# Kernel tuning notes

Hardware: AMD Instinct MI355X
Metric: run time of the kernel (lower is better)

Reference implementation:

```python
import math
import jax, jax.numpy as jnp
from jax import lax

D_MODEL = 1024
BATCH = 4
SEQ = 4096
DEPTH = 2

CHUNK = 64
EPS = 1e-6
D_MIX = D_MODEL
CONV_K = 4

SSD_HEADS = 8
SSD_HEAD_DIM = 64
SSD_DIM = SSD_HEADS * SSD_HEAD_DIM
SSD_GROUPS = 2
SSD_STATE = 128
SSD_CONV_DIM = SSD_DIM + 2 * SSD_GROUPS * SSD_STATE

ATT_HEADS = 4
ATT_KV_HEADS = 2
ATT_HEAD_DIM = 64
ATT_DIM = ATT_HEADS * ATT_HEAD_DIM
ATT_KV_DIM = ATT_KV_HEADS * ATT_HEAD_DIM
WINDOW = 128
WIN_CHUNKS = WINDOW // CHUNK

GDN_HEADS = 4
GDN_HEAD_K = 64
GDN_HEAD_V = 64
GDN_KDIM = GDN_HEADS * GDN_HEAD_K
GDN_DIM = GDN_HEADS * GDN_HEAD_V
GDN_CONV_DIM = 2 * GDN_KDIM + GDN_DIM

FF = ((8 * D_MODEL // 3 + 255) // 256) * 256

IN_SIZES = (ATT_DIM, ATT_KV_DIM, ATT_KV_DIM,
            SSD_DIM, SSD_CONV_DIM, SSD_HEADS,
            GDN_CONV_DIM, GDN_DIM, GDN_HEADS, GDN_HEADS)
IN_COLS = sum(IN_SIZES)


def _offsets(sizes):
    out, acc = [], 0
    for s in sizes[:-1]:
        acc += s
        out.append(acc)
    return out


def rmsnorm(x, w):
    xf = x.astype(jnp.float32)
    y = xf * lax.rsqrt(jnp.mean(xf * xf, axis=-1, keepdims=True) + EPS)
    return (y * w.astype(jnp.float32)).astype(x.dtype)


def l2norm(x):
    return x * lax.rsqrt(jnp.sum(x * x, axis=-1, keepdims=True) + EPS)


def causal_dwconv(x, w, b=None):
    k = w.shape[0]
    t = x.shape[1]
    xp = jnp.pad(x, ((0, 0), (k - 1, 0), (0, 0)))
    y = xp[:, 0:t] * w[0]
    for i in range(1, k):
        y = y + xp[:, i:i + t] * w[i]
    if b is not None:
        y = y + b
    return y


def alibi_slopes(n):
    return 2.0 ** (-8.0 * jnp.arange(1, n + 1, dtype=jnp.float32) / n)


def lower_exp_diff(cs):
    n = cs.shape[-1]
    tril = jnp.tril(jnp.ones((n, n), dtype=bool))
    diff = cs[..., :, None] - cs[..., None, :]
    return jnp.where(tril, jnp.exp(jnp.where(tril, diff, 0.0)), 0.0)


def swa_sink_alibi(q, k, v, sinks):
    bsz, t = q.shape[0], q.shape[1]
    nc = t // CHUNK
    grp = ATT_HEADS // ATT_KV_HEADS
    band = (WIN_CHUNKS + 1) * CHUNK
    qc = q.reshape(bsz, nc, CHUNK, ATT_KV_HEADS, grp, ATT_HEAD_DIM)
    padw = ((0, 0), (WIN_CHUNKS * CHUNK, 0), (0, 0))
    kp = jnp.pad(k, padw).reshape(bsz, nc + WIN_CHUNKS, CHUNK, ATT_KV_HEADS, ATT_HEAD_DIM)
    vp = jnp.pad(v, padw).reshape(bsz, nc + WIN_CHUNKS, CHUNK, ATT_KV_HEADS, ATT_HEAD_DIM)
    kb = jnp.concatenate([kp[:, j:j + nc] for j in range(WIN_CHUNKS + 1)], axis=2)
    vb = jnp.concatenate([vp[:, j:j + nc] for j in range(WIN_CHUNKS + 1)], axis=2)
    s = jnp.einsum('bcikgd,bcjkd->bckgij', qc, kb).astype(jnp.float32) * (ATT_HEAD_DIM ** -0.5)
    qi = jnp.arange(CHUNK)[:, None]
    kj = jnp.arange(band)[None, :]
    dist = jnp.abs(qi + WIN_CHUNKS * CHUNK - kj).astype(jnp.float32)
    slopes = alibi_slopes(ATT_HEADS).reshape(ATT_KV_HEADS, grp)
    s = s - slopes[:, :, None, None] * dist
    key_chunk = jnp.arange(nc)[:, None] - WIN_CHUNKS + (jnp.arange(band) // CHUNK)[None, :]
    valid = key_chunk >= 0
    s = jnp.where(valid[None, :, None, None, None, :], s, -jnp.inf)
    sink = jnp.broadcast_to(sinks.astype(jnp.float32).reshape(1, 1, ATT_KV_HEADS, grp, 1, 1),
                            s.shape[:-1] + (1,))
    p = jax.nn.softmax(jnp.concatenate([s, sink], axis=-1), axis=-1)[..., :band]
    o = jnp.einsum('bckgij,bcjkd->bcikgd', p.astype(v.dtype), vb)
    return o.reshape(bsz, t, ATT_DIM)


def ssd_mixer(z, xbc, dt, conv_w, conv_b, dt_bias, a_log, d_skip, norm_w):
    bsz, t = xbc.shape[0], xbc.shape[1]
    nc = t // CHUNK
    hpg = SSD_HEADS // SSD_GROUPS
    xbc = jax.nn.silu(causal_dwconv(xbc, conv_w, conv_b)).astype(jnp.float32)
    xs, bm, cm = jnp.split(xbc, [SSD_DIM, SSD_DIM + SSD_GROUPS * SSD_STATE], axis=-1)
    xs = xs.reshape(bsz, t, SSD_HEADS, SSD_HEAD_DIM)
    bm = jnp.repeat(bm.reshape(bsz, t, SSD_GROUPS, SSD_STATE), hpg, axis=2)
    cm = jnp.repeat(cm.reshape(bsz, t, SSD_GROUPS, SSD_STATE), hpg, axis=2)
    dt = jax.nn.softplus(dt.astype(jnp.float32) + dt_bias.astype(jnp.float32))
    a = -jnp.exp(a_log.astype(jnp.float32))
    xc = (xs * dt[..., None]).reshape(bsz, nc, CHUNK, SSD_HEADS, SSD_HEAD_DIM)
    bc = bm.reshape(bsz, nc, CHUNK, SSD_HEADS, SSD_STATE)
    cc = cm.reshape(bsz, nc, CHUNK, SSD_HEADS, SSD_STATE)
    da = (dt * a).reshape(bsz, nc, CHUNK, SSD_HEADS).transpose(0, 3, 1, 2)
    a_cs = jnp.cumsum(da, axis=-1)
    lmat = lower_exp_diff(a_cs)
    scores = jnp.einsum('bclhn,bcshn->bhcls', cc, bc) * lmat
    y_diag = jnp.einsum('bhcls,bcshp->bclhp', scores, xc)
    decay_states = jnp.exp(a_cs[..., -1:] - a_cs)
    chunk_states = jnp.einsum('bclhn,bhcl,bclhp->bchpn', bc, decay_states, xc)
    chunk_decay = jnp.exp(a_cs[..., -1])

    def step(state, inp):
        new, dec = inp
        return state * dec[..., None, None] + new, state

    init = jnp.zeros((bsz, SSD_HEADS, SSD_HEAD_DIM, SSD_STATE), jnp.float32)
    _, prev = lax.scan(step, init, (chunk_states.transpose(1, 0, 2, 3, 4),
                                    chunk_decay.transpose(2, 0, 1)))
    prev = prev.transpose(1, 0, 2, 3, 4)
    y_off = jnp.einsum('bclhn,bchpn,bhcl->bclhp', cc, prev, jnp.exp(a_cs))
    y = (y_diag + y_off).reshape(bsz, t, SSD_HEADS, SSD_HEAD_DIM) + xs * d_skip.astype(jnp.float32)[:, None]
    g = y.reshape(bsz, t, SSD_DIM) * jax.nn.silu(z.astype(jnp.float32))
    g = g.reshape(bsz, t, SSD_GROUPS, SSD_DIM // SSD_GROUPS)
    g = g * lax.rsqrt(jnp.mean(g * g, axis=-1, keepdims=True) + EPS)
    return (g.reshape(bsz, t, SSD_DIM) * norm_w.astype(jnp.float32)).astype(z.dtype)


def gdn_mixer(qkv, z, b, a, conv_w, dt_bias, a_log, norm_w):
    bsz, t = qkv.shape[0], qkv.shape[1]
    nc = t // CHUNK
    qkv = jax.nn.silu(causal_dwconv(qkv, conv_w)).astype(jnp.float32)
    q, k, v = jnp.split(qkv, [GDN_KDIM, 2 * GDN_KDIM], axis=-1)
    q = l2norm(q.reshape(bsz, t, GDN_HEADS, GDN_HEAD_K)) * (GDN_HEAD_K ** -0.5)
    k = l2norm(k.reshape(bsz, t, GDN_HEADS, GDN_HEAD_K))
    v = v.reshape(bsz, t, GDN_HEADS, GDN_HEAD_V)
    beta = jax.nn.sigmoid(b.astype(jnp.float32))
    g = -jnp.exp(a_log.astype(jnp.float32)) * jax.nn.softplus(a.astype(jnp.float32) + dt_bias.astype(jnp.float32))

    def chunks(u):
        return u.reshape(bsz, nc, CHUNK, GDN_HEADS, u.shape[-1]).transpose(0, 3, 1, 2, 4)

    qc, kc, vc = chunks(q), chunks(k), chunks(v)
    betac = beta.reshape(bsz, nc, CHUNK, GDN_HEADS).transpose(0, 3, 1, 2)
    gc = jnp.cumsum(g.reshape(bsz, nc, CHUNK, GDN_HEADS).transpose(0, 3, 1, 2), axis=-1)
    decay = lower_exp_diff(gc)
    kbeta = kc * betac[..., None]
    strict = jnp.tril(jnp.einsum('bhcid,bhcjd->bhcij', kbeta, kc) * decay, -1)
    rhs = jnp.concatenate([vc * betac[..., None], kbeta * jnp.exp(gc)[..., None]], axis=-1)
    sol = lax.linalg.triangular_solve(strict, rhs, left_side=True, lower=True, unit_diagonal=True)
    u, w = jnp.split(sol, [GDN_HEAD_V], axis=-1)
    qk = jnp.einsum('bhcid,bhcjd->bhcij', qc, kc) * decay

    def step(state, inp):
        q_i, k_i, u_i, w_i, qk_i, g_i = inp
        v_new = u_i - jnp.einsum('bhld,bhde->bhle', w_i, state)
        o = (jnp.einsum('bhld,bhde->bhle', q_i * jnp.exp(g_i)[..., None], state)
             + jnp.einsum('bhls,bhse->bhle', qk_i, v_new))
        g_last = g_i[..., -1]
        state = (state * jnp.exp(g_last)[..., None, None]
                 + jnp.einsum('bhld,bhle->bhde', k_i * jnp.exp(g_last[..., None] - g_i)[..., None], v_new))
        return state, o

    xs = tuple(jnp.moveaxis(u_, 2, 0) for u_ in (qc, kc, u, w, qk, gc))
    init = jnp.zeros((bsz, GDN_HEADS, GDN_HEAD_K, GDN_HEAD_V), jnp.float32)
    _, o = lax.scan(step, init, xs)
    o = o.transpose(1, 0, 3, 2, 4).reshape(bsz, t, GDN_HEADS, GDN_HEAD_V)
    o = o * lax.rsqrt(jnp.mean(o * o, axis=-1, keepdims=True) + EPS) * norm_w.astype(jnp.float32)
    o = o * jax.nn.silu(z.astype(jnp.float32).reshape(bsz, t, GDN_HEADS, GDN_HEAD_V))
    return o.reshape(bsz, t, GDN_DIM).astype(z.dtype)


def setup_inputs(seed: int = 0) -> dict:
    key = jax.random.key(seed)
    ks = jax.random.split(key, 24)
    L = DEPTH

    def nrm(k, shape, scale):
        return jax.random.normal(k, shape, jnp.float32) * scale

    def gain(k, shape):
        return 1.0 + 0.05 * jax.random.normal(k, shape, jnp.float32)

    def dt_bias_init(k, shape):
        u = jax.random.uniform(k, shape, jnp.float32, math.log(1e-3), math.log(1e-1))
        dtv = jnp.exp(u)
        return dtv + jnp.log(-jnp.expm1(-dtv))

    def a_log_init(k, shape):
        return jnp.log(jax.random.uniform(k, shape, jnp.float32, 1.0, 16.0))

    return {
        "x": nrm(ks[0], (BATCH, SEQ, D_MODEL), 1.0),
        "pre_mix_norm": gain(ks[1], (L, D_MODEL)),
        "post_mix_norm": gain(ks[2], (L, D_MODEL)),
        "pre_ffn_norm": gain(ks[3], (L, D_MODEL)),
        "post_ffn_norm": gain(ks[4], (L, D_MODEL)),
        "w_in": nrm(ks[5], (L, D_MODEL, IN_COLS), D_MODEL ** -0.5),
        "w_out": nrm(ks[6], (L, D_MIX, D_MODEL), D_MIX ** -0.5),
        "attn_sinks": nrm(ks[7], (L, ATT_HEADS), 0.5),
        "ssd_conv_w": nrm(ks[8], (L, CONV_K, SSD_CONV_DIM), CONV_K ** -0.5),
        "ssd_conv_b": nrm(ks[9], (L, SSD_CONV_DIM), 0.01),
        "ssd_dt_bias": dt_bias_init(ks[10], (L, SSD_HEADS)),
        "ssd_A_log": a_log_init(ks[11], (L, SSD_HEADS)),
        "ssd_D": 1.0 + 0.1 * jax.random.normal(ks[12], (L, SSD_HEADS), jnp.float32),
        "ssd_norm_w": gain(ks[13], (L, SSD_DIM)),
        "gdn_conv_w": nrm(ks[14], (L, CONV_K, GDN_CONV_DIM), CONV_K ** -0.5),
        "gdn_dt_bias": dt_bias_init(ks[15], (L, GDN_HEADS)),
        "gdn_A_log": a_log_init(ks[16], (L, GDN_HEADS)),
        "gdn_norm_w": gain(ks[17], (L, GDN_HEAD_V)),
        "ffn_w_gate": nrm(ks[18], (L, D_MODEL, FF), D_MODEL ** -0.5),
        "ffn_w_up": nrm(ks[19], (L, D_MODEL, FF), D_MODEL ** -0.5),
        "ffn_w_down": nrm(ks[20], (L, FF, D_MODEL), FF ** -0.5),
    }


def reference(x, pre_mix_norm, post_mix_norm, pre_ffn_norm, post_ffn_norm, w_in, w_out,
              attn_sinks, ssd_conv_w, ssd_conv_b, ssd_dt_bias, ssd_A_log, ssd_D, ssd_norm_w,
              gdn_conv_w, gdn_dt_bias, gdn_A_log, gdn_norm_w, ffn_w_gate, ffn_w_up, ffn_w_down):
    offs = _offsets(IN_SIZES)
# ... rest of the reference not shown
```

## Files before the change

kernel.hip:

```cpp
#include <hip/hip_runtime.h>
#include <hip/hip_cooperative_groups.h>
#include <cstdio>
#include <cstdint>
namespace cg = cooperative_groups;
namespace pg8 {
#define PG8_LAS __attribute__((address_space(3)))
typedef unsigned short bf16_t;
typedef short bf16x8 __attribute__((ext_vector_type(8)));
typedef float f32x4 __attribute__((ext_vector_type(4)));
typedef unsigned u32x4 __attribute__((ext_vector_type(4)));
constexpr int BM = 256, BK = 64, HALF = 128, HTB = HALF * BK * 2  , STAGE_BYTES = 8 * HTB, NXCD = 8, WGM = 8;

__host__ __device__ __forceinline__ int lds_byte(int r, int c) { const int st = (r >> 4) * 2 + (c >> 5), rr = r & 15, cc = c & 31, ob = rr * 64 + cc * 2; return st * 1024 + (ob ^ (((ob >> 9) & 1) << 5)); }
__host__ __device__ __forceinline__ void stage_rc(int b, int& R, int& C) { const int st = b / 1024, sb = b % 1024, swz = sb ^ (((sb >> 9) & 1) << 5); R = (st >> 1) * 16 + swz / 64; C = (st & 1) * 32 + (swz % 64) / 2; }
__host__ __device__ __forceinline__ int perm32(int rho) { const int n = rho >> 4, i = rho & 15; return 8 * (i >> 2) + 4 * n + (i & 3); }

struct Unit { int pm, pn; };
struct Gemm { const bf16_t* A; const bf16_t* Bt; int M, N, K; };

struct StaticOrder {
    int nM, nN, nwg, G, c;
    __host__ __device__ void init(int M, int N, int G_, int c_) { nM = M / BM; nN = N / BM; nwg = nM * nN; G = G_; c = c_; }
    __host__ __device__ bool next(int i, Unit& u) const {
        const long L = (long)i * G + c; if (L >= nwg) return false;
// ... 168 lines not shown
#undef PG8_MMA
#undef PG8_WAIT_V
#undef PG8_WAIT_L
#undef PG8_BAR
#undef PG8_SCHED
}
}
constexpr int BATCH = 4, SEQ = 4096, DM = 1024, NCH = 64, CH = 64, MTOK = BATCH * SEQ, DEPTH = 2;
constexpr int NPROJ = 3072, IN_COLS = 3088, FF = 2816;
constexpr float EPS = 1e-6f;
constexpr size_t MiB = 1u << 20;
constexpr size_t WS_SMALL = 1 * MiB, WS_ACS = 2 * MiB, WS_CDEC = 2 * MiB + 512 * 1024, WS_EGL = 2 * MiB + 768 * 1024;
constexpr size_t WS_WIN = 3 * MiB, WS_WOUT = 9 * MiB, WS_WGU = 11 * MiB, WS_WDN = 22 * MiB;
constexpr size_t WS_XN = 28 * MiB;
constexpr size_t WS_GU = 28 * MiB, WS_GW = 36 * MiB, WS_GQE = 44 * MiB, WS_GQK = 52 * MiB, WS_GKDT = 244 * MiB;
constexpr size_t WS_PROJ = 60 * MiB, WS_H = 60 * MiB;
constexpr size_t WS_MIX = 156 * MiB;
constexpr size_t WS_STATES = 188 * MiB, WS_YPART = 220 * MiB, WS_CCONV = 236 * MiB, WS_TMP = 188 * MiB;
constexpr size_t WS_END = 252 * MiB;
constexpr int LDS_BYTES = 147456;
#ifndef REP_C
#define REP_C 1
#endif
#ifndef RG_CONV
#define RG_CONV 1
#endif
#ifndef RG_KK
#define RG_KK 1
#endif
#ifndef RG_SOLVE
#define RG_SOLVE 1
#endif
#ifndef REP_C1
#define REP_C1 1
#endif
#ifndef REP_C2
#define REP_C2 1
#endif
#ifndef REP_D
#define REP_D 1
#endif
#ifndef REP_E
#define REP_E 1
#endif

#define LAS __attribute__((address_space(3)))
// ... 56 lines not shown
DEV void convert_weights(const Params& p, int l, LAS unsigned char* lds, int gw, int NGW, int wave, int lane) {
    LAS float* scr = (LAS float*)(lds + wave * 8448);
    const float* win = p.w_in + (size_t)l * DM * IN_COLS; const float* wout = p.w_out + (size_t)l * DM * DM;
    const float* wg = p.w_gate + (size_t)l * DM * FF; const float* wu = p.w_up + (size_t)l * DM * FF; const float* wd = p.w_down + (size_t)l * FF * DM;
    bf16* WIN = (bf16*)(p.ws + WS_WIN); bf16* WOUT = (bf16*)(p.ws + WS_WOUT); bf16* WGU = (bf16*)(p.ws + WS_WGU); bf16* WDN = (bf16*)(p.ws + WS_WDN);
    constexpr int I_IN = 16 * 96, I_OUT = 16 * 32, I_G = 16 * 88, I_D = 44 * 32;
    constexpr int NIT = I_IN + I_OUT + 2 * I_G + I_D;
    for (int it = gw; it < NIT; it += NGW) {
        int r = it;
        if (r < I_IN) { const int kb = r / 96, nb = r % 96;
            if (nb < 64) tr_item(win, IN_COLS, 0, WIN, DM, 0, 1, scr, kb, nb, lane); else tr_item(win, IN_COLS, 2056, WIN, DM, 2048, 1, scr, kb, nb - 64, lane);
            continue; } r -= I_IN;
        if (r < I_OUT) { tr_item(wout, DM, 0, WOUT, DM, 0, 1, scr, r / 32, r % 32, lane); continue; } r -= I_OUT;
        if (r < I_G) { tr_item(wg, FF, 0, WGU, DM, 0, 2, scr, r / 88, r % 88, lane); continue; } r -= I_G;
        if (r < I_G) { tr_item(wu, FF, 0, WGU, DM, 1, 2, scr, r / 88, r % 88, lane); continue; } r -= I_G;
        tr_item(wd, DM, 0, WDN, FF, 0, 1, scr, r / 32, r % 32, lane);
    }
}
DEV void stage_small(const Params& p, int l, LAS float* wsT, int tid) {
    const float* win = p.w_in + (size_t)l * DM * IN_COLS;
    for (int idx = tid; idx < 16 * DM; idx += 512) { const int k = idx >> 4, c = idx & 15; const int sc = c < 8 ? 2048 + c : 3072 + c; wsT[c * DM + k] = win[(size_t)k * IN_COLS + sc]; }
}
template <int MODE>
DEV void rowpass(const float* res, const float* tmp, const float* wpost, const float* wnext, float* xout, bf16* XN, float* SMALL, const LAS float* wsT, int gw, int NGW, int lane) {
    f32x4 wp[4], wn[4];
#pragma unroll
    for (int j = 0; j < 4; ++j) {
        if (MODE != 0) wp[j] = *((const f32x4*)wpost + lane + 64 * j);
        if (MODE != 3) wn[j] = *((const f32x4*)wnext + lane + 64 * j);
    }
    for (int m = gw; m < MTOK; m += NGW) {
        f32x4 v[4];
#pragma unroll
        for (int j = 0; j < 4; ++j) v[j] = *((const f32x4*)(res + (size_t)m * DM) + lane + 64 * j);
        if (MODE != 0) {
            f32x4 t[4]; float ss = 0.f;
#pragma unroll
            for (int j = 0; j < 4; ++j) { t[j] = *((const f32x4*)(tmp + (size_t)m * DM) + lane + 64 * j); ss += (t[j].x * t[j].x + t[j].y * t[j].y) + (t[j].z * t[j].z + t[j].w * t[j].w); }
            const float rstd = rsqrtf(wave_sum(ss) * (1.0f / DM) + EPS);
#pragma unroll
            for (int j = 0; j < 4; ++j) { v[j] = v[j] + t[j] * rstd * wp[j]; *((f32x4*)(xout + (size_t)m * DM) + lane + 64 * j) = v[j]; }
        }
        if (MODE != 3) {
            float ss = 0.f;
#pragma unroll
            for (int j = 0; j < 4; ++j) ss += (v[j].x * v[j].x + v[j].y * v[j].y) + (v[j].z * v[j].z + v[j].w * v[j].w);
            const float rstd = rsqrtf(wave_sum(ss) * (1.0f / DM) + EPS);
#pragma unroll
            for (int j = 0; j < 4; ++j) { v[j] = v[j] * rstd * wn[j];
                u32x2 o; o.x = pk2(v[j].x, v[j].y); o.y = pk2(v[j].z, v[j].w); *((u32x2*)(XN + (size_t)m * DM) + lane + 64 * j) = o; }
            if (MODE == 0 || MODE == 2) {
                float mine = 0.f;
#pragma unroll
                for (int c = 0; c < 16; ++c) { float s = 0.f; asm volatile("" ::: "memory");
#pragma unroll
                    for (int j = 0; j < 4; ++j) { const f32x4 w = *((const LAS f32x4*)(wsT + c * DM) + lane + 64 * j); s += (v[j].x * w.x + v[j].y * w.y) + (v[j].z * w.z + v[j].w * w.w); }
                    s = red16_sum(s); mine = ((lane & 15) == c) ? s : mine; }
                mine += __shfl_xor(mine, 16); mine += __shfl_xor(mine, 32);
                if (lane < 16) SMALL[(size_t)m * 16 + lane] = mine;
            }
        }
// ... 160 lines not shown
            const LAS bf16* xp = XsT + h * 64 * 72 + p0 * 72 + lr;
            u32x2 o; o.x = pk2(acc[0] + Dh * bf2f(xp[0]), acc[1] + Dh * bf2f(xp[72])); o.y = pk2(acc[2] + Dh * bf2f(xp[144]), acc[3] + Dh * bf2f(xp[216]));
            *(u32x2*)(YPART + (t0 + lr) * 512 + hh * 64 + p0) = o; }
#pragma unroll
        for (int pi = 0; pi < 2; ++pi) { const int pt = (wave & 1) * 2 + pi;
            bf16x8 xf[2];
#pragma unroll
            for (int k = 0; k < 2; ++k) { const int l0 = k * 32 + (lane >> 4) * 8;
                const u32x4 xw = *(const LAS u32x4*)(XsT + h * 64 * 72 + (pt * 16 + (lane & 15)) * 72 + l0);
                const f32x4 f0 = *(const LAS f32x4*)(fS + h * 64 + l0), f1 = *(const LAS f32x4*)(fS + h * 64 + l0 + 4);
                u32x4 o; o.x = pk2(bflo(xw.x) * f0.x, bfhi(xw.x) * f0.y); o.y = pk2(bflo(xw.y) * f0.z, bfhi(xw.y) * f0.w);
                o.z = pk2(bflo(xw.z) * f1.x, bfhi(xw.z) * f1.y); o.w = pk2(bflo(xw.w) * f1.z, bfhi(xw.w) * f1.w);
                xf[k] = __builtin_bit_cast(bf16x8, o); }
            for (int nt = 0; nt < 8; ++nt) {
                f32x4 acc = (f32x4){0.f, 0.f, 0.f, 0.f};
#pragma unroll
                for (int k = 0; k < 2; ++k) { const bf16x8 bfr = *(const LAS bf16x8*)(BmT + (nt * 16 + (lane & 15)) * 72 + k * 32 + (lane >> 4) * 8);
                    acc = __builtin_amdgcn_mfma_f32_16x16x32_bf16(bfr, xf[k], acc, 0, 0, 0); }
                u32x2 o; o.x = pk2(acc[0], acc[1]); o.y = pk2(acc[2], acc[3]);
                *(u32x2*)(STATES + ((((size_t)b * NCH + c) * 8 + hh) * 64 + pt * 16 + (lane & 15)) * 128 + nt * 16 + (lane >> 4) * 4) = o; } }
    }
    __syncthreads();
}
DEV void ssd_scan_unit(const Params& p, int u, int tid) {
    asm volatile("" : "+v"(tid));
    bf16* STATES = (bf16*)(p.ws + WS_STATES); const float* CDEC = (const float*)(p.ws + WS_CDEC);
    const int idx = u * 512 + tid, b = idx >> 14, rem = idx & 16383, hh = rem >> 11, pn = rem & 2047;
    bf16* base = STATES + ((size_t)b * NCH * 8 + hh) * 8192 + (size_t)pn * 4;
    const float* dec = CDEC + (size_t)b * NCH * 8 + hh;
    float s0 = 0.f, s1 = 0.f, s2 = 0.f, s3 = 0.f;
    for (int c0 = 0; c0 < NCH; c0 += 8) {
        u32x2 nw[8]; float d[8];
#pragma unroll
        for (int k = 0; k < 8; ++k) { nw[k] = *(const u32x2*)(base + (size_t)(c0 + k) * 8 * 8192); d[k] = dec[(c0 + k) * 8]; }
#pragma unroll
        for (int k = 0; k < 8; ++k) { u32x2 o; o.x = pk2(s0, s1); o.y = pk2(s2, s3); *(u32x2*)(base + (size_t)(c0 + k) * 8 * 8192) = o;
            s0 = s0 * d[k] + bflo(nw[k].x); s1 = s1 * d[k] + bfhi(nw[k].x); s2 = s2 * d[k] + bflo(nw[k].y); s3 = s3 * d[k] + bfhi(nw[k].y); }
    }
}
DEV void ssd_p3_unit(const Params& p, int l, int u, LAS unsigned char* lds, int tid) {
    asm volatile("" : "+v"(tid));
    const int b = u >> 7, c = (u >> 1) & 63, g = u & 1, wave = tid >> 6, lane = tid & 63;
    const bf16* PROJ = (const bf16*)(p.ws + WS_PROJ); const float* ACS = (const float*)(p.ws + WS_ACS);
    const bf16* STATES = (const bf16*)(p.ws + WS_STATES); const bf16* YPART = (const bf16*)(p.ws + WS_YPART); const bf16* CCONV = (const bf16*)(p.ws + WS_CCONV);
    bf16* MIX = (bf16*)(p.ws + WS_MIX);
    LAS bf16* Cm = (LAS bf16*)lds;
    LAS bf16* Prev = Cm + 64 * 136;
    LAS float* Gb = (LAS float*)Prev;
    LAS float* acsS = (LAS float*)(Prev + 4 * 64 * 136);
    const size_t t0 = (size_t)b * SEQ + (size_t)c * CH;
    const int h = wave >> 1, hh = g * 4 + h;
    u32x4 rc[2], rp[8]; u32x2 ry[8], rz[8]; float racs = 0.f;
#pragma unroll
    for (int k = 0; k < 2; ++k) { const int idx = tid + k * 512, r = idx >> 4, v = idx & 15; rc[k] = *(const u32x4*)(CCONV + (t0 + r) * 256 + g * 128 + v * 8); }
#pragma unroll
    for (int k = 0; k < 8; ++k) { const int idx = tid + k * 512, hq = idx >> 10, r = (idx >> 4) & 63, v = idx & 15;
        rp[k] = *(const u32x4*)(STATES + ((((size_t)b * NCH + c) * 8 + g * 4 + hq) * 64 + r) * 128 + v * 8); }
    if (tid < 256) racs = ACS[(t0 + (tid & 63)) * 8 + g * 4 + (tid >> 6)];
#pragma unroll
    for (int ti = 0; ti < 8; ++ti) { const int tt = (wave & 1) * 8 + ti, mt = tt >> 2, nt = tt & 3, lr = mt * 16 + (lane & 15), p0 = nt * 16 + (lane >> 4) * 4;
        ry[ti] = *(const u32x2*)(YPART + (t0 + lr) * 512 + hh * 64 + p0); rz[ti] = *(const u32x2*)(PROJ + (t0 + lr) * NPROJ + 512 + hh * 64 + p0); }
// ... 154 lines not shown
                for (int j = 0; j < 16 * rb; ++j) { const float xj = xp[j * 128]; const f32x4 a = *(const LAS f32x4*)(ap + j * 64);
                    r0 -= a.x * xj; r1 -= a.y * xj; r2 -= a.z * xj; r3 -= a.w * xj; }
                rp[0] = r0; rp[128] = r1; rp[256] = r2; rp[384] = r3;
                __syncthreads();
            }
            float rv[16];
#pragma unroll
            for (int jj = 0; jj < 16; ++jj) rv[jj] = R[(16 * rb + jj) * 128 + col];
#pragma unroll
            for (int k = 0; k < 4; ++k) { const int ii = 4 * q + k; const LAS f32x4* dp = (const LAS f32x4*)(Dv + rb * 256 + ii * 16);
                const f32x4 d0 = dp[0], d1 = dp[1], d2 = dp[2], d3 = dp[3];
                const float acc = ((d0.x * rv[0] + d0.y * rv[1]) + (d0.z * rv[2] + d0.w * rv[3])) + ((d1.x * rv[4] + d1.y * rv[5]) + (d1.z * rv[6] + d1.w * rv[7]))
                                + ((d2.x * rv[8] + d2.y * rv[9]) + (d2.z * rv[10] + d2.w * rv[11])) + ((d3.x * rv[12] + d3.y * rv[13]) + (d3.z * rv[14] + d3.w * rv[15]));
                Xn[(16 * rb + ii) * 128 + col] = acc; dstg[(16 * rb + ii) * 64] = (bf16)f2bf(acc); }
            __syncthreads();
        }
    }
    }
}
DEV void gdn_scan_block(const Params& p, int bh, LAS unsigned char* lds, int tid) {
    asm volatile("" : "+v"(tid));
    const int b = bh >> 2, hg = bh & 3, wave = tid >> 6, lane = tid & 63;
    const size_t ub0 = (size_t)bh * 64;
    const bf16* GM[5] = {(const bf16*)(p.ws + WS_GW) + ub0 * 4096, (const bf16*)(p.ws + WS_GQE) + ub0 * 4096, (const bf16*)(p.ws + WS_GQK) + ub0 * 4096,
                         (const bf16*)(p.ws + WS_GKDT) + ub0 * 4096, (const bf16*)(p.ws + WS_GU) + ub0 * 4096};
    const float* EGL = (const float*)(p.ws + WS_EGL) + ub0;
    bf16* MIX = (bf16*)(p.ws + WS_MIX);
    LAS bf16* OPS = (LAS bf16*)lds;
    LAS bf16* St = OPS + 2 * 5 * 4608;
    LAS bf16* VnT = St + 2 * 4608;
    const int row = tid >> 3, vv = tid & 7;
    for (int idx = tid; idx < 4608; idx += 512) St[idx] = 0;
#pragma unroll
    for (int m = 0; m < 5; ++m) *(LAS u32x4*)(OPS + m * 4608 + row * 72 + vv * 8) = *(const u32x4*)(GM[m] + row * 64 + vv * 8);
    f32x4 Sacc[2] = {(f32x4){0.f, 0.f, 0.f, 0.f}, (f32x4){0.f, 0.f, 0.f, 0.f}};
    __syncthreads();
    for (int c = 0; c < NCH; ++c) {
        const LAS bf16* Wb = OPS + (c & 1) * 5 * 4608; const LAS bf16* QEb = Wb + 4608; const LAS bf16* QKb = Wb + 2 * 4608; const LAS bf16* KDTb = Wb + 3 * 4608; const LAS bf16* Ub = Wb + 4 * 4608;
        const LAS bf16* Sc = St + (c & 1) * 4608; LAS bf16* Sn = St + ((c + 1) & 1) * 4608;
        u32x4 nx[5];
        if (c + 1 < NCH) {
#pragma unroll
            for (int m = 0; m < 5; ++m) nx[m] = *(const u32x4*)(GM[m] + (size_t)(c + 1) * 4096 + row * 64 + vv * 8);
        }
        const float egl = EGL[c];
#pragma unroll
        for (int ti = 0; ti < 2; ++ti) { const int tt = wave * 2 + ti, mt = tt >> 2, nt = tt & 3;
            const f32x4 acc = mma_tile(Wb + mt * 16 * 72, 72, Sc + nt * 16 * 72, 72, 64, lane, (f32x4){0.f, 0.f, 0.f, 0.f});
            const int e = nt * 16 + (lane & 15), l0 = mt * 16 + (lane >> 4) * 4;
            float vn[4];
#pragma unroll
            for (int j = 0; j < 4; ++j) vn[j] = bf2f(Ub[(l0 + j) * 72 + e]) - acc[j];
            u32x2 o; o.x = pk2(vn[0], vn[1]); o.y = pk2(vn[2], vn[3]);
            *(LAS u32x2*)(VnT + e * 72 + l0) = o; }
        __syncthreads();
#pragma unroll
        for (int ti = 0; ti < 2; ++ti) { const int tt = wave * 2 + ti, mt = tt >> 2, nt = tt & 3;
            f32x4 acc = mma_tile(QEb + mt * 16 * 72, 72, Sc + nt * 16 * 72, 72, 64, lane, (f32x4){0.f, 0.f, 0.f, 0.f});
            acc = mma_tile(QKb + mt * 16 * 72, 72, VnT + nt * 16 * 72, 72, 64, lane, acc);
            const int e = nt * 16 + (lane & 15), l0 = mt * 16 + (lane >> 4) * 4;
            bf16* dst = MIX + ((size_t)b * SEQ + (size_t)c * CH + l0) * DM + 768 + hg * 64 + e;
#pragma unroll
            for (int j = 0; j < 4; ++j) dst[(size_t)j * DM] = (bf16)f2bf(acc[j]);
            Sacc[ti] = Sacc[ti] * egl;
            Sacc[ti] = mma_tile(KDTb + mt * 16 * 72, 72, VnT + nt * 16 * 72, 72, 64, lane, Sacc[ti]);
            u32x2 o; o.x = pk2(Sacc[ti][0], Sacc[ti][1]); o.y = pk2(Sacc[ti][2], Sacc[ti][3]);
            *(LAS u32x2*)(Sn + e * 72 + l0) = o; }
        if (c + 1 < NCH) {
            LAS bf16* nb = OPS + ((c + 1) & 1) * 5 * 4608;
#pragma unroll
            for (int m = 0; m < 5; ++m) *(LAS u32x4*)(nb + m * 4608 + row * 72 + vv * 8) = nx[m];
        }
        __syncthreads();
    }
}
DEV void gdn_post(const Params& p, int l, int gw, int NGW, int lane) {
    bf16* MIX = (bf16*)(p.ws + WS_MIX); const bf16* PROJ = (const bf16*)(p.ws + WS_PROJ);
    const f32x4 nw = *((const f32x4*)(p.gnorm_w + (size_t)l * 64) + (lane & 15));
    for (int m = gw; m < MTOK; m += NGW) {
        bf16* op = MIX + (size_t)m * DM + 768 + lane * 4;
        const u32x2 ow = *(const u32x2*)op; const u32x2 zw = *(const u32x2*)(PROJ + (size_t)m * NPROJ + 2816 + lane * 4);
        const float o0 = bflo(ow.x), o1 = bfhi(ow.x), o2 = bflo(ow.y), o3 = bfhi(ow.y);
        float ss = (o0 * o0 + o1 * o1) + (o2 * o2 + o3 * o3);
        ss = red16_sum(ss);
        const float rstd = rsqrtf(ss * (1.0f / 64.0f) + EPS);
        u32x2 r; r.x = pk2(o0 * rstd * nw.x * silu(bflo(zw.x)), o1 * rstd * nw.y * silu(bfhi(zw.x))); r.y = pk2(o2 * rstd * nw.z * silu(bflo(zw.y)), o3 * rstd * nw.w * silu(bfhi(zw.y)));
        *(u32x2*)op = r;
    }
}

#define XB_TMO      128
#define XB_XCNT(j)  (256  + 64 * (j))
#define XB_XSUB(j)  (1280 + 64 * (j))
#define XB_XGEN(j)  (2304 + 64 * (j))
#define XB_TOP      3328
#define XB_TOPGEN   3392
// ... 44 lines not shown
            __builtin_amdgcn_fence(__ATOMIC_RELEASE, "agent");
            asm volatile("s_waitcnt vmcnt(0)" ::: "memory");
            const unsigned og = xb_add(&bar[XB_TOP], 1u);
            const unsigned tg = og / nx;
            if (og + 1u == (tg + 1u) * nx) xb_add(&bar[XB_TOPGEN], 1u);
            else XB_SPIN(xb_ld(&bar[XB_TOPGEN]) == tg, bar);
            __builtin_amdgcn_fence(__ATOMIC_ACQUIRE, "agent");
            xb_add(&bar[XB_XGEN(b.x)], 1u);
            asm volatile("s_waitcnt vmcnt(0)" ::: "memory");
        } else {
            XB_SPIN(xb_ld(&bar[XB_XGEN(b.x)]) == gen, bar);
            __builtin_amdgcn_fence(__ATOMIC_ACQUIRE, "agent");
            asm volatile("s_waitcnt vmcnt(0)" ::: "memory");
        }
    }
    __syncthreads();
}
__global__ void __launch_bounds__(512, 2) fwd_megakernel(Params p) {
    extern __shared__ __attribute__((aligned(16))) unsigned char lds_raw[];
    cg::grid_group grid = cg::this_grid();
    LAS unsigned char* lds = (LAS unsigned char*)lds_raw;
    const int tid = threadIdx.x, lane = tid & 63, wave = __builtin_amdgcn_readfirstlane(tid >> 6);
    const int G = gridDim.x, bx = blockIdx.x, gw = bx * 8 + wave, NGW = G * 8;
    bf16* XN = (bf16*)(p.ws + WS_XN); float* SMALL = (float*)(p.ws + WS_SMALL); float* TMP = (float*)(p.ws + WS_TMP);
    bf16* PROJ = (bf16*)(p.ws + WS_PROJ); bf16* MIX = (bf16*)(p.ws + WS_MIX); bf16* HB = (bf16*)(p.ws + WS_H);
    LAS float* wsT = (LAS float*)(lds + 69632);
    volatile LAS unsigned* misc = (volatile LAS unsigned*)(lds + 147200);
    if (tid < 4) misc[tid] = 0u;
    __syncthreads();
    XcdBarrier xbar = xcd_barrier_post((unsigned*)p.ws, misc);
#define GSYNC() xcd_barrier(xbar)

#define PHASE_IDS() int tidp = threadIdx.x; int lq = l; asm volatile("" : "+v"(tidp), "+s"(lq)); const int lanep = tidp & 63; const int wavep = __builtin_amdgcn_readfirstlane(tidp >> 6); const int gwp = bx * 8 + wavep; (void)lanep; (void)gwp; (void)lq
#pragma unroll 1
    for (int l = 0; l < DEPTH; ++l) {
        {
            PHASE_IDS();
            convert_weights(p, lq, lds, gwp, NGW, wavep, lanep);
            if (lq == 0) {
                stage_small(p, 0, wsT, tidp);
                __syncthreads();
                rowpass<0>(p.x, nullptr, nullptr, p.pre_mix, nullptr, XN, SMALL, wsT, gwp, NGW, lanep);
            }
        }
        if (l == 0) grid.sync(); else GSYNC();
#ifdef REP_SYNC
        for (int rep = 0; rep < REP_SYNC; ++rep) GSYNC();
#endif
        {
            pg8::Gemm g{XN, (const bf16*)(p.ws + WS_WIN), MTOK, NPROJ, DM}; pg8::StaticOrder S; S.init(MTOK, NPROJ, G, bx);
            pg8::EpiStoreBf16 E{PROJ, NPROJ};
            pg8::gemm_phase<pg8::EpiStoreBf16, pg8::StaticOrder, true, true>(lds, g, S, E);
        }
        GSYNC();
        {
            PHASE_IDS();
            for (int rep = 0; rep < REP_C; ++rep) {
                if (rep) GSYNC();
                for (int u = bx; u < 1536; u += G) {
                    if (u < 1024) { for (int r2 = 0; r2 < REP_C1; ++r2) gdn_pre_unit(p, lq, u, lds, tidp); }
                    else { for (int r2 = 0; r2 < REP_C2; ++r2) ssd_p1_unit(p, lq, u - 1024, lds, tidp); } }
            }
        }
        GSYNC();
        {
            PHASE_IDS();
            for (int rep = 0; rep < REP_D; ++rep) {
                if (rep) GSYNC();
                if (bx < 16) gdn_scan_block(p, bx, lds, tidp);
                else { for (int u = bx - 16; u < 640; u += G - 16) { if (u < 128) { if (rep == 0) ssd_scan_unit(p, u, tidp); } else attn_unit(p, lq, u - 128, lds, tidp); } }
            }
        }
        GSYNC();
        {
            PHASE_IDS();
            for (int rep = 0; rep < REP_E; ++rep) {
                if (rep) GSYNC();
                for (int u = bx; u < 512; u += G) ssd_p3_unit(p, lq, u, lds, tidp);
            }
            gdn_post(p, lq, gwp, NGW, lanep);
        }
        GSYNC();
        {
            pg8::Gemm g{MIX, (const bf16*)(p.ws + WS_WOUT), MTOK, DM, DM}; pg8::StaticOrder S; S.init(MTOK, DM, G, bx);
            pg8::EpiStoreF32 E{TMP, DM};
            pg8::gemm_phase<pg8::EpiStoreF32, pg8::StaticOrder, true, true>(lds, g, S, E);
        }
        GSYNC();
        {
            PHASE_IDS();
            rowpass<1>(lq == 0 ? p.x : p.out, TMP, p.post_mix + (size_t)lq * DM, p.pre_ffn + (size_t)lq * DM, p.out, XN, nullptr, wsT, gwp, NGW, lanep);
        }
        GSYNC();
        {
            pg8::Gemm g{XN, (const bf16*)(p.ws + WS_WGU), MTOK, 2 * FF, DM}; pg8::StaticOrder S; S.init(MTOK, 2 * FF, G, bx);
            pg8::EpiSwiGLU E{HB, FF};
            pg8::gemm_phase<pg8::EpiSwiGLU, pg8::StaticOrder, true, true>(lds, g, S, E);
        }
        GSYNC();
        {
            pg8::Gemm g{HB, (const bf16*)(p.ws + WS_WDN), MTOK, DM, FF}; pg8::StaticOrder S; S.init(MTOK, DM, G, bx);
            pg8::EpiStoreF32 E{TMP, DM};
            pg8::gemm_phase<pg8::EpiStoreF32, pg8::StaticOrder, true, true>(lds, g, S, E);
        }
        GSYNC();
        {
            PHASE_IDS();
            if (lq + 1 < DEPTH) {
                stage_small(p, lq + 1, wsT, tidp);
                __syncthreads();
                rowpass<2>(p.out, TMP, p.post_ffn + (size_t)lq * DM, p.pre_mix + (size_t)(lq + 1) * DM, p.out, XN, SMALL, wsT, gwp, NGW, lanep);
                __syncthreads();
            } else {
                rowpass<3>(p.out, TMP, p.post_ffn + (size_t)lq * DM, nullptr, p.out, nullptr, nullptr, wsT, gwp, NGW, lanep);
            }
        }
    }
}

extern "C" void kernel_launch(void* const* d_in, const int* in_sizes, int n_in, void* d_out, int out_size, void* d_ws, size_t ws_size, hipStream_t stream) {
    static int grid = 0;
    if (grid == 0) {
        if (n_in != 21 || out_size != MTOK * DM || ws_size < WS_END) { fprintf(stderr, "kernel_launch: unexpected shapes (n_in %d out %d ws %zu)\n", n_in, out_size, ws_size); grid = -1; return; }
        int dev = 0, cus = 0, per_cu = 0;
        hipGetDevice(&dev); hipDeviceGetAttribute(&cus, hipDeviceAttributeMultiprocessorCount, dev);
        if (hipFuncSetAttribute((const void*)fwd_megakernel, hipFuncAttributeMaxDynamicSharedMemorySize, LDS_BYTES) != hipSuccess) { fprintf(stderr, "kernel_launch: hipFuncSetAttribute failed\n"); grid = -1; return; }
// ... 16 lines not shown
```

Baseline: 1.595 ms.

## Restructure GDN scan with producer waves, rebalance SSD phases, store GEMM outputs as bf16

```diff
diff --git a/kernel.hip b/kernel.hip
--- a/kernel.hip
+++ b/kernel.hip
@@ -214,6 +214,9 @@
 #ifndef REP_C
 #define REP_C 1
 #endif
+#ifndef REP_ATT
+#define REP_ATT 1
+#endif
 #ifndef RG_CONV
 #define RG_CONV 1
 #endif
@@ -316,7 +319,7 @@
     for (int idx = tid; idx < 16 * DM; idx += 512) { const int k = idx >> 4, c = idx & 15; const int sc = c < 8 ? 2048 + c : 3072 + c; wsT[c * DM + k] = win[(size_t)k * IN_COLS + sc]; }
 }
 template <int MODE>
-DEV void rowpass(const float* res, const float* tmp, const float* wpost, const float* wnext, float* xout, bf16* XN, float* SMALL, const LAS float* wsT, int gw, int NGW, int lane) {
+DEV void rowpass(const float* res, const bf16* tmp, const float* wpost, const float* wnext, float* xout, bf16* XN, float* SMALL, const LAS float* wsT, int gw, int NGW, int lane) {
     f32x4 wp[4], wn[4];
 #pragma unroll
     for (int j = 0; j < 4; ++j) {
@@ -330,7 +333,7 @@
         if (MODE != 0) {
             f32x4 t[4]; float ss = 0.f;
 #pragma unroll
-            for (int j = 0; j < 4; ++j) { t[j] = *((const f32x4*)(tmp + (size_t)m * DM) + lane + 64 * j); ss += (t[j].x * t[j].x + t[j].y * t[j].y) + (t[j].z * t[j].z + t[j].w * t[j].w); }
+            for (int j = 0; j < 4; ++j) { const u32x2 tw = *((const u32x2*)(tmp + (size_t)m * DM) + lane + 64 * j); t[j] = (f32x4){bflo(tw.x), bfhi(tw.x), bflo(tw.y), bfhi(tw.y)}; ss += (t[j].x * t[j].x + t[j].y * t[j].y) + (t[j].z * t[j].z + t[j].w * t[j].w); }
             const float rstd = rsqrtf(wave_sum(ss) * (1.0f / DM) + EPS);
 #pragma unroll
             for (int j = 0; j < 4; ++j) { v[j] = v[j] + t[j] * rstd * wp[j]; *((f32x4*)(xout + (size_t)m * DM) + lane + 64 * j) = v[j]; }
@@ -537,21 +540,23 @@
     }
     __syncthreads();
 }
-DEV void ssd_scan_unit(const Params& p, int u, int tid) {
+DEV void ssd_scan_all(const Params& p, int bx, LAS unsigned char* lds, int tid) {
     asm volatile("" : "+v"(tid));
     bf16* STATES = (bf16*)(p.ws + WS_STATES); const float* CDEC = (const float*)(p.ws + WS_CDEC);
-    const int idx = u * 512 + tid, b = idx >> 14, rem = idx & 16383, hh = rem >> 11, pn = rem & 2047;
-    bf16* base = STATES + ((size_t)b * NCH * 8 + hh) * 8192 + (size_t)pn * 4;
-    const float* dec = CDEC + (size_t)b * NCH * 8 + hh;
-    float s0 = 0.f, s1 = 0.f, s2 = 0.f, s3 = 0.f;
-    for (int c0 = 0; c0 < NCH; c0 += 8) {
-        u32x2 nw[8]; float d[8];
-#pragma unroll
-        for (int k = 0; k < 8; ++k) { nw[k] = *(const u32x2*)(base + (size_t)(c0 + k) * 8 * 8192); d[k] = dec[(c0 + k) * 8]; }
-#pragma unroll
-        for (int k = 0; k < 8; ++k) { u32x2 o; o.x = pk2(s0, s1); o.y = pk2(s2, s3); *(u32x2*)(base + (size_t)(c0 + k) * 8 * 8192) = o;
-            s0 = s0 * d[k] + bflo(nw[k].x); s1 = s1 * d[k] + bfhi(nw[k].x); s2 = s2 * d[k] + bflo(nw[k].y); s3 = s3 * d[k] + bfhi(nw[k].y); }
-    }
+    LAS float* decS = (LAS float*)lds;
+    const int idx = bx * 512 + tid, b = idx >> 15, rem = idx & 32767, hh = rem >> 12, pn2 = rem & 4095;
+    if (tid < 64) decS[tid] = CDEC[((size_t)b * NCH + tid) * 8 + hh];
+    unsigned* base = (unsigned*)(STATES + ((size_t)b * NCH * 8 + hh) * 8192) + pn2;
+    unsigned nw[NCH];
+#pragma unroll
+    for (int c = 0; c < NCH; ++c) nw[c] = base[(size_t)c * 8 * 4096];
+    __syncthreads();
+    float s0 = 0.f, s1 = 0.f;
+#pragma unroll
+    for (int c = 0; c < NCH; ++c) { const float d = decS[c];
+        base[(size_t)c * 8 * 4096] = pk2(s0, s1);
+        s0 = s0 * d + bflo(nw[c]); s1 = s1 * d + bfhi(nw[c]); }
+    __syncthreads();
 }
 DEV void ssd_p3_unit(const Params& p, int l, int u, LAS unsigned char* lds, int tid) {
     asm volatile("" : "+v"(tid));
@@ -752,56 +757,102 @@
     asm volatile("" : "+v"(tid));
     const int b = bh >> 2, hg = bh & 3, wave = tid >> 6, lane = tid & 63;
     const size_t ub0 = (size_t)bh * 64;
-    const bf16* GM[5] = {(const bf16*)(p.ws + WS_GW) + ub0 * 4096, (const bf16*)(p.ws + WS_GQE) + ub0 * 4096, (const bf16*)(p.ws + WS_GQK) + ub0 * 4096,
-                         (const bf16*)(p.ws + WS_GKDT) + ub0 * 4096, (const bf16*)(p.ws + WS_GU) + ub0 * 4096};
+    const bf16* GM0 = (const bf16*)(p.ws + WS_GW) + ub0 * 4096; const bf16* GM1 = (const bf16*)(p.ws + WS_GQE) + ub0 * 4096;
+    const bf16* GM2 = (const bf16*)(p.ws + WS_GQK) + ub0 * 4096; const bf16* GM3 = (const bf16*)(p.ws + WS_GKDT) + ub0 * 4096;
+    const bf16* GM4 = (const bf16*)(p.ws + WS_GU) + ub0 * 4096;
     const float* EGL = (const float*)(p.ws + WS_EGL) + ub0;
     bf16* MIX = (bf16*)(p.ws + WS_MIX);
     LAS bf16* OPS = (LAS bf16*)lds;
-    LAS bf16* St = OPS + 2 * 5 * 4608;
-    LAS bf16* VnT = St + 2 * 4608;
-    const int row = tid >> 3, vv = tid & 7;
-    for (int idx = tid; idx < 4608; idx += 512) St[idx] = 0;
-#pragma unroll
-    for (int m = 0; m < 5; ++m) *(LAS u32x4*)(OPS + m * 4608 + row * 72 + vv * 8) = *(const u32x4*)(GM[m] + row * 64 + vv * 8);
-    f32x4 Sacc[2] = {(f32x4){0.f, 0.f, 0.f, 0.f}, (f32x4){0.f, 0.f, 0.f, 0.f}};
-    __syncthreads();
-    for (int c = 0; c < NCH; ++c) {
-        const LAS bf16* Wb = OPS + (c & 1) * 5 * 4608; const LAS bf16* QEb = Wb + 4608; const LAS bf16* QKb = Wb + 2 * 4608; const LAS bf16* KDTb = Wb + 3 * 4608; const LAS bf16* Ub = Wb + 4 * 4608;
-        const LAS bf16* Sc = St + (c & 1) * 4608; LAS bf16* Sn = St + ((c + 1) & 1) * 4608;
-        u32x4 nx[5];
-        if (c + 1 < NCH) {
-#pragma unroll
-            for (int m = 0; m < 5; ++m) nx[m] = *(const u32x4*)(GM[m] + (size_t)(c + 1) * 4096 + row * 64 + vv * 8);
-        }
-        const float egl = EGL[c];
-#pragma unroll
-        for (int ti = 0; ti < 2; ++ti) { const int tt = wave * 2 + ti, mt = tt >> 2, nt = tt & 3;
-            const f32x4 acc = mma_tile(Wb + mt * 16 * 72, 72, Sc + nt * 16 * 72, 72, 64, lane, (f32x4){0.f, 0.f, 0.f, 0.f});
-            const int e = nt * 16 + (lane & 15), l0 = mt * 16 + (lane >> 4) * 4;
-            float vn[4];
-#pragma unroll
-            for (int j = 0; j < 4; ++j) vn[j] = bf2f(Ub[(l0 + j) * 72 + e]) - acc[j];
-            u32x2 o; o.x = pk2(vn[0], vn[1]); o.y = pk2(vn[2], vn[3]);
-            *(LAS u32x2*)(VnT + e * 72 + l0) = o; }
+    LAS bf16* PRV = OPS + 2 * 5 * 4608;
+    LAS float* egS = (LAS float*)(PRV + 4 * 2 * 1152);
+    if (tid < 64) egS[tid] = EGL[tid];
+    if (wave < 4) {
+        const int es = wave, fr = lane & 15, fq = lane >> 4;
+        LAS bf16* Stp = PRV + es * 2304; LAS bf16* Vtp = Stp + 1152;
+        for (int i = lane; i < 1152; i += 64) Stp[i] = 0;
+        f32x4 Sacc[4];
+#pragma unroll
+        for (int mt = 0; mt < 4; ++mt) Sacc[mt] = (f32x4){0.f, 0.f, 0.f, 0.f};
+        bf16* obase = MIX + ((size_t)b * SEQ + fr) * DM + 768 + hg * 64 + es * 16 + fq * 4;
         __syncthreads();
-#pragma unroll
-        for (int ti = 0; ti < 2; ++ti) { const int tt = wave * 2 + ti, mt = tt >> 2, nt = tt & 3;
-            f32x4 acc = mma_tile(QEb + mt * 16 * 72, 72, Sc + nt * 16 * 72, 72, 64, lane, (f32x4){0.f, 0.f, 0.f, 0.f});
-            acc = mma_tile(QKb + mt * 16 * 72, 72, VnT + nt * 16 * 72, 72, 64, lane, acc);
-            const int e = nt * 16 + (lane & 15), l0 = mt * 16 + (lane >> 4) * 4;
-            bf16* dst = MIX + ((size_t)b * SEQ + (size_t)c * CH + l0) * DM + 768 + hg * 64 + e;
-#pragma unroll
-            for (int j = 0; j < 4; ++j) dst[(size_t)j * DM] = (bf16)f2bf(acc[j]);
-            Sacc[ti] = Sacc[ti] * egl;
-            Sacc[ti] = mma_tile(KDTb + mt * 16 * 72, 72, VnT + nt * 16 * 72, 72, 64, lane, Sacc[ti]);
-            u32x2 o; o.x = pk2(Sacc[ti][0], Sacc[ti][1]); o.y = pk2(Sacc[ti][2], Sacc[ti][3]);
-            *(LAS u32x2*)(Sn + e * 72 + l0) = o; }
-        if (c + 1 < NCH) {
-            LAS bf16* nb = OPS + ((c + 1) & 1) * 5 * 4608;
-#pragma unroll
-            for (int m = 0; m < 5; ++m) *(LAS u32x4*)(nb + m * 4608 + row * 72 + vv * 8) = nx[m];
-        }
+#pragma unroll 2
+        for (int c = 0; c < NCH; ++c) {
+            const LAS bf16* Wb = OPS + (c & 1) * 5 * 4608;
+            const int fo = fr * 72 + fq * 8;
+            const bf16x8 fS0 = *(const LAS bf16x8*)(Stp + fo), fS1 = *(const LAS bf16x8*)(Stp + fo + 32);
+            bf16x8 fW[4][2], fQE[4][2], fQK[4][2], fKD[4][2]; u32x2 uw[4];
+#pragma unroll
+            for (int mt = 0; mt < 4; ++mt)
+#pragma unroll
+                for (int ks = 0; ks < 2; ++ks) fW[mt][ks] = *(const LAS bf16x8*)(Wb + mt * 16 * 72 + fo + ks * 32);
+#pragma unroll
+            for (int mt = 0; mt < 4; ++mt) uw[mt] = *(const LAS u32x2*)(Wb + 4 * 4608 + (mt * 16 + fr) * 72 + es * 16 + fq * 4);
+#pragma unroll
+            for (int mt = 0; mt < 4; ++mt)
+#pragma unroll
+                for (int ks = 0; ks < 2; ++ks) fQE[mt][ks] = *(const LAS bf16x8*)(Wb + 4608 + mt * 16 * 72 + fo + ks * 32);
+#pragma unroll
+            for (int mt = 0; mt < 4; ++mt)
+#pragma unroll
+                for (int ks = 0; ks < 2; ++ks) fKD[mt][ks] = *(const LAS bf16x8*)(Wb + 3 * 4608 + mt * 16 * 72 + fo + ks * 32);
+#pragma unroll
+            for (int mt = 0; mt < 4; ++mt)
+#pragma unroll
+                for (int ks = 0; ks < 2; ++ks) fQK[mt][ks] = *(const LAS bf16x8*)(Wb + 2 * 4608 + mt * 16 * 72 + fo + ks * 32);
+            const float egl = egS[c];
+            f32x4 av[4], ov[4];
+#pragma unroll
+            for (int mt = 0; mt < 4; ++mt) {
+                av[mt] = __builtin_amdgcn_mfma_f32_16x16x32_bf16(fS0, fW[mt][0], (f32x4){0.f, 0.f, 0.f, 0.f}, 0, 0, 0);
+                av[mt] = __builtin_amdgcn_mfma_f32_16x16x32_bf16(fS1, fW[mt][1], av[mt], 0, 0, 0); }
+#pragma unroll
+            for (int mt = 0; mt < 4; ++mt) {
+                ov[mt] = __builtin_amdgcn_mfma_f32_16x16x32_bf16(fS0, fQE[mt][0], (f32x4){0.f, 0.f, 0.f, 0.f}, 0, 0, 0);
+                ov[mt] = __builtin_amdgcn_mfma_f32_16x16x32_bf16(fS1, fQE[mt][1], ov[mt], 0, 0, 0); }
+#pragma unroll
+            for (int mt = 0; mt < 4; ++mt) {
+                LAS bf16* vp = Vtp + (fq * 4) * 72 + mt * 16 + fr;
+                vp[0] = (bf16)f2bf(bflo(uw[mt].x) - av[mt][0]); vp[72] = (bf16)f2bf(bfhi(uw[mt].x) - av[mt][1]);
+                vp[144] = (bf16)f2bf(bflo(uw[mt].y) - av[mt][2]); vp[216] = (bf16)f2bf(bfhi(uw[mt].y) - av[mt][3]); }
+            const bf16x8 fV0 = *(const LAS bf16x8*)(Vtp + fo), fV1 = *(const LAS bf16x8*)(Vtp + fo + 32);
+#pragma unroll
+            for (int mt = 0; mt < 4; ++mt) {
+                f32x4 sa = Sacc[mt] * egl;
+                sa = __builtin_amdgcn_mfma_f32_16x16x32_bf16(fKD[mt][0], fV0, sa, 0, 0, 0);
+                sa = __builtin_amdgcn_mfma_f32_16x16x32_bf16(fKD[mt][1], fV1, sa, 0, 0, 0);
+                Sacc[mt] = sa;
+                u32x2 sw; sw.x = pk2(sa[0], sa[1]); sw.y = pk2(sa[2], sa[3]);
+                *(LAS u32x2*)(Stp + fr * 72 + mt * 16 + fq * 4) = sw; }
+#pragma unroll
+            for (int mt = 0; mt < 4; ++mt) {
+                f32x4 o = __builtin_amdgcn_mfma_f32_16x16x32_bf16(fV0, fQK[mt][0], ov[mt], 0, 0, 0);
+                o = __builtin_amdgcn_mfma_f32_16x16x32_bf16(fV1, fQK[mt][1], o, 0, 0, 0);
+                u32x2 ow; ow.x = pk2(o[0], o[1]); ow.y = pk2(o[2], o[3]);
+                *(u32x2*)(obase + ((size_t)c * CH + mt * 16) * DM) = ow; }
+            __syncthreads();
+        }
+    } else {
+        const int lt = tid - 256;
+        u32x4 rg[4][10];
+#define GDN_ISSUE(k, ch) { const size_t co = (size_t)((ch) < NCH ? (ch) : NCH - 1) * 4096; \
+            _Pragma("unroll") for (int h2 = 0; h2 < 2; ++h2) { const int idx = lt + h2 * 256, row = idx >> 3, v = idx & 7; \
+                rg[k][0 + h2] = *(const u32x4*)(GM0 + co + row * 64 + v * 8); rg[k][2 + h2] = *(const u32x4*)(GM1 + co + row * 64 + v * 8); \
+                rg[k][4 + h2] = *(const u32x4*)(GM2 + co + row * 64 + v * 8); rg[k][6 + h2] = *(const u32x4*)(GM3 + co + row * 64 + v * 8); \
+                rg[k][8 + h2] = *(const u32x4*)(GM4 + co + row * 64 + v * 8); } }
+#define GDN_COMMIT(k, set) { LAS bf16* sb = OPS + (set) * 5 * 4608; \
+            _Pragma("unroll") for (int m = 0; m < 5; ++m) _Pragma("unroll") for (int h2 = 0; h2 < 2; ++h2) { const int idx = lt + h2 * 256, row = idx >> 3, v = idx & 7; \
+                *(LAS u32x4*)(sb + m * 4608 + row * 72 + v * 8) = rg[k][m * 2 + h2]; } }
+        GDN_ISSUE(0, 0) GDN_ISSUE(1, 1) GDN_ISSUE(2, 2) GDN_ISSUE(3, 3)
+        GDN_COMMIT(0, 0)
         __syncthreads();
+        for (int c = 0; c < NCH; c += 4) {
+            GDN_COMMIT(1, 1) GDN_ISSUE(0, c + 4) __syncthreads();
+            GDN_COMMIT(2, 0) GDN_ISSUE(1, c + 5) __syncthreads();
+            GDN_COMMIT(3, 1) GDN_ISSUE(2, c + 6) __syncthreads();
+            GDN_COMMIT(0, 0) GDN_ISSUE(3, c + 7) __syncthreads();
+        }
+#undef GDN_ISSUE
+#undef GDN_COMMIT
     }
 }
 DEV void gdn_post(const Params& p, int l, int gw, int NGW, int lane) {
@@ -892,7 +943,7 @@
     LAS unsigned char* lds = (LAS unsigned char*)lds_raw;
     const int tid = threadIdx.x, lane = tid & 63, wave = __builtin_amdgcn_readfirstlane(tid >> 6);
     const int G = gridDim.x, bx = blockIdx.x, gw = bx * 8 + wave, NGW = G * 8;
-    bf16* XN = (bf16*)(p.ws + WS_XN); float* SMALL = (float*)(p.ws + WS_SMALL); float* TMP = (float*)(p.ws + WS_TMP);
+    bf16* XN = (bf16*)(p.ws + WS_XN); float* SMALL = (float*)(p.ws + WS_SMALL); bf16* TMP = (bf16*)(p.ws + WS_TMP);
     bf16* PROJ = (bf16*)(p.ws + WS_PROJ); bf16* MIX = (bf16*)(p.ws + WS_MIX); bf16* HB = (bf16*)(p.ws + WS_H);
     LAS float* wsT = (LAS float*)(lds + 69632);
     volatile LAS unsigned* misc = (volatile LAS unsigned*)(lds + 147200);
@@ -925,21 +976,18 @@
         GSYNC();
         {
             PHASE_IDS();
-            for (int rep = 0; rep < REP_C; ++rep) {
-                if (rep) GSYNC();
-                for (int u = bx; u < 1536; u += G) {
-                    if (u < 1024) { for (int r2 = 0; r2 < REP_C1; ++r2) gdn_pre_unit(p, lq, u, lds, tidp); }
-                    else { for (int r2 = 0; r2 < REP_C2; ++r2) ssd_p1_unit(p, lq, u - 1024, lds, tidp); } }
-            }
+            for (int u = bx; u < 1024; u += G) gdn_pre_unit(p, lq, u, lds, tidp);
         }
         GSYNC();
         {
             PHASE_IDS();
-            for (int rep = 0; rep < REP_D; ++rep) {
-                if (rep) GSYNC();
-                if (bx < 16) gdn_scan_block(p, bx, lds, tidp);
-                else { for (int u = bx - 16; u < 640; u += G - 16) { if (u < 128) { if (rep == 0) ssd_scan_unit(p, u, tidp); } else attn_unit(p, lq, u - 128, lds, tidp); } }
-            }
+            if (bx < 16) gdn_scan_block(p, bx, lds, tidp);
+            else { for (int u = bx - 16; u < 1024; u += G - 16) { if (u < 512) ssd_p1_unit(p, lq, u, lds, tidp); else attn_unit(p, lq, u - 512, lds, tidp); } }
+        }
+        GSYNC();
+        {
+            PHASE_IDS();
+            for (int vb = bx; vb < 256; vb += G) ssd_scan_all(p, vb, lds, tidp);
         }
         GSYNC();
         {
@@ -953,8 +1001,8 @@
         GSYNC();
         {
             pg8::Gemm g{MIX, (const bf16*)(p.ws + WS_WOUT), MTOK, DM, DM}; pg8::StaticOrder S; S.init(MTOK, DM, G, bx);
-            pg8::EpiStoreF32 E{TMP, DM};
-            pg8::gemm_phase<pg8::EpiStoreF32, pg8::StaticOrder, true, true>(lds, g, S, E);
+            pg8::EpiStoreBf16 E{TMP, DM};
+            pg8::gemm_phase<pg8::EpiStoreBf16, pg8::StaticOrder, true, true>(lds, g, S, E);
         }
         GSYNC();
         {
@@ -970,8 +1018,8 @@
         GSYNC();
         {
             pg8::Gemm g{HB, (const bf16*)(p.ws + WS_WDN), MTOK, DM, FF}; pg8::StaticOrder S; S.init(MTOK, DM, G, bx);
-            pg8::EpiStoreF32 E{TMP, DM};
-            pg8::gemm_phase<pg8::EpiStoreF32, pg8::StaticOrder, true, true>(lds, g, S, E);
+            pg8::EpiStoreBf16 E{TMP, DM};
+            pg8::gemm_phase<pg8::EpiStoreBf16, pg8::StaticOrder, true, true>(lds, g, S, E);
         }
         GSYNC();
         {
```

Result: faster. 1.450 ms (-9.1%).
